# Performance work log

Measured on AMD Instinct MI355X. Metric: run time of the kernel, lower is better.

The kernel has to match this reference:

```python
"""Hybrid causal decoder trunk: 4 interleaved layers.

Layer i uses token mixer (i mod 2):
  even layers: multi-head latent attention (low-rank q and kv compression, decoupled rotary key)
  odd layers:  dilated sliding-window attention, three head groups with (window, dilation)
               pairs (128,1), (512,4), (2048,16), merged per position by softmax denominators.
Every layer: x += mixer(rmsnorm(x)); x += conv_ffn(rmsnorm(x)). Final rmsnorm.

Inputs:  x (BATCH, SEQ, D_MODEL) float32, positions (BATCH, SEQ) int32, plus weights.
Output:  (BATCH, SEQ, D_MODEL).
"""
import jax, jax.numpy as jnp
from jax import lax

D_MODEL = 2048
BATCH = 4
SEQ = 4096
DEPTH = 4

N_MIXERS = 2
N_MLA_LAYERS = (DEPTH + N_MIXERS - 1) // N_MIXERS
N_DIL_LAYERS = DEPTH // N_MIXERS

ROPE_THETA = 500000.0
NORM_EPS = 1e-6
ATTN_BLOCK = 128

MLA_HEADS = 16
MLA_Q_RANK = 512
MLA_KV_RANK = 512
MLA_NOPE = 128
MLA_ROPE = 64
MLA_V = 128

DIL_GROUPS = ((128, 1), (512, 4), (2048, 16))
DIL_HEADS = 16
DIL_HEAD_DIM = 128
DIL_ROT = DIL_HEAD_DIM // 4

FFN_HIDDEN = 5632
CONV_WIDTH = 3


def rms_norm(x, g):
    xf = x.astype(jnp.float32)
    y = xf * lax.rsqrt(jnp.mean(xf * xf, axis=-1, keepdims=True) + NORM_EPS)
    return (y * g.astype(jnp.float32)).astype(x.dtype)


def rope(x, positions):
    r = x.shape[-1]
    inv_freq = ROPE_THETA ** (-jnp.arange(0, r, 2, dtype=jnp.float32) / r)
    ang = positions.astype(jnp.float32)[..., None] * inv_freq
    cos = jnp.cos(ang)[:, :, None, :]
    sin = jnp.sin(ang)[:, :, None, :]
    xf = x.astype(jnp.float32)
    x1, x2 = xf[..., : r // 2], xf[..., r // 2:]
    out = jnp.concatenate([x1 * cos - x2 * sin, x2 * cos + x1 * sin], axis=-1)
    return out.astype(x.dtype)


def partial_rope(x, positions):
    return jnp.concatenate([rope(x[..., :DIL_ROT], positions), x[..., DIL_ROT:]], axis=-1)


def dense_causal_attention(q, k, v, scale):
    B, S, H, Dk = q.shape
    nb = S // ATTN_BLOCK
    qb = q.reshape(B, nb, ATTN_BLOCK, H, Dk).transpose(1, 0, 2, 3, 4)
    k_idx = jnp.arange(S)
    starts = jnp.arange(nb) * ATTN_BLOCK

    def one_block(args):
        q_blk, start = args
        s = jnp.einsum('bqhd,bkhd->bhqk', q_blk, k, preferred_element_type=jnp.float32) * scale
        q_idx = start + jnp.arange(ATTN_BLOCK)
        mask = k_idx[None, :] <= q_idx[:, None]
        s = jnp.where(mask, s, -jnp.inf)
        p = jax.nn.softmax(s, axis=-1).astype(v.dtype)
        return jnp.einsum('bhqk,bkhd->bqhd', p, v)

    out = lax.map(one_block, (qb, starts))
    return out.transpose(1, 0, 2, 3, 4).reshape(B, S, H, v.shape[-1])


def mla_mixer(h, positions, wq_a, q_norm, wq_b, wkv_a, kv_norm, wkv_b, wo):
    B, S, _ = h.shape
    q = (rms_norm(h @ wq_a, q_norm) @ wq_b).reshape(B, S, MLA_HEADS, MLA_NOPE + MLA_ROPE)
    q_nope, q_pe = q[..., :MLA_NOPE], rope(q[..., MLA_NOPE:], positions)
    kv_a = h @ wkv_a
    c_kv = kv_a[..., :MLA_KV_RANK]
    k_pe = rope(kv_a[..., None, MLA_KV_RANK:], positions)
    kv = (rms_norm(c_kv, kv_norm) @ wkv_b).reshape(B, S, MLA_HEADS, MLA_NOPE + MLA_V)
    k_nope, v = kv[..., :MLA_NOPE], kv[..., MLA_NOPE:]
    q_full = jnp.concatenate([q_nope, q_pe], axis=-1)
    k_full = jnp.concatenate(
        [k_nope, jnp.broadcast_to(k_pe, (B, S, MLA_HEADS, MLA_ROPE))], axis=-1)
    o = dense_causal_attention(q_full, k_full, v, (MLA_NOPE + MLA_ROPE) ** -0.5)
    return o.reshape(B, S, MLA_HEADS * MLA_V) @ wo


def dilated_group_attention(q, k, v, window, dilation, scale):
    """Causal dilated window: query t attends to t, t-d, t-2d, ..., t-window.
    Keys are gathered by stride (residue classes mod d), then a banded block
    window of span window//d is applied inside each residue class.
    Returns output (B, S, H, hd) and log softmax denominator (B, S, H)."""
    B, S, H, hd = q.shape
    span = window // dilation
    L = S // dilation
    nb = -(-L // ATTN_BLOCK)
    Lp = nb * ATTN_BLOCK
    Q = ATTN_BLOCK

    def to_residue(t):
        t = t.reshape(B, L, dilation, H, hd).transpose(0, 2, 1, 3, 4).reshape(B * dilation, L, H, hd)
        t = jnp.pad(t, ((0, 0), (0, Lp - L), (0, 0), (0, 0)))
        return t.reshape(B * dilation, nb, Q, H, hd)

    def with_prev(t):
        prev = jnp.pad(t[:, :-1], ((0, 0), (1, 0), (0, 0), (0, 0), (0, 0)))
        return jnp.concatenate([prev, t], axis=2)

    qr = to_residue(q)
    kb = with_prev(to_residue(k))
    vb = with_prev(to_residue(v))
    s = jnp.einsum('nbqhd,nbkhd->nbhqk', qr, kb, preferred_element_type=jnp.float32) * scale
    qi = jnp.arange(Q)[:, None]
    ki = jnp.arange(2 * Q)[None, :]
    dist = qi + Q - ki
    band = (dist >= 0) & (dist <= span)
    has_prev = (jnp.arange(nb) > 0)[:, None, None] | (ki >= Q)[None]
    mask = band[None] & has_prev
    s = jnp.where(mask[None, :, None], s, -jnp.inf)
    lse = jax.nn.logsumexp(s, axis=-1)
    p = jnp.exp(s - lse[..., None]).astype(v.dtype)
    o = jnp.einsum('nbhqk,nbkhd->nbqhd', p, vb)
    o = o.reshape(B * dilation, Lp, H, hd)[:, :L]
    o = o.reshape(B, dilation, L, H, hd).transpose(0, 2, 1, 3, 4).reshape(B, S, H, hd)
    lse = lse.transpose(0, 1, 3, 2).reshape(B * dilation, Lp, H)[:, :L]
    lse = lse.reshape(B, dilation, L, H).transpose(0, 2, 1, 3).reshape(B, S, H)
    return o, lse


def dilated_mixer(h, positions, w_in, wo):
    B, S, _ = h.shape
    G = len(DIL_GROUPS)
    qkv = (h @ w_in).reshape(B, S, G, 3, DIL_HEADS, DIL_HEAD_DIM)
    outs, lses = [], []
    for g, (window, dilation) in enumerate(DIL_GROUPS):
        q = partial_rope(qkv[:, :, g, 0], positions)
        k = partial_rope(qkv[:, :, g, 1], positions)
        v = qkv[:, :, g, 2]
        o, l = dilated_group_attention(q, k, v, window, dilation, DIL_HEAD_DIM ** -0.5)
        outs.append(o)
        lses.append(l)
    alpha = jax.nn.softmax(jnp.stack(lses), axis=0)
    o = jnp.einsum('gbsh,gbshd->bshd', alpha, jnp.stack(outs).astype(jnp.float32)).astype(h.dtype)
    return o.reshape(B, S, DIL_HEADS * DIL_HEAD_DIM) @ wo


def conv_ffn(h, w_up, conv_w, conv_b, w_down):
    S = h.shape[1]
    u = h @ w_up
    up = jnp.pad(u, ((0, 0), (CONV_WIDTH - 1, 0), (0, 0)))
    c = conv_b + up[:, 0:S] * conv_w[0]
    for j in range(1, CONV_WIDTH):
        c = c + up[:, j:j + S] * conv_w[j]
    gate, val = c[..., :FFN_HIDDEN], c[..., FFN_HIDDEN:]
    return (jax.nn.silu(gate) * val) @ w_down


def setup_inputs(seed: int = 0) -> dict:
    key = jax.random.key(seed)
    ks = iter(jax.random.split(key, 32))

    def w(shape, fan_in):
        return jax.random.normal(next(ks), shape, jnp.float32) * fan_in ** -0.5

    def gain(shape):
        return 1.0 + 0.01 * jax.random.normal(next(ks), shape, jnp.float32)

    NA, ND = N_MLA_LAYERS, N_DIL_LAYERS
    G = len(DIL_GROUPS)
    return {
        "x": jax.random.normal(next(ks), (BATCH, SEQ, D_MODEL), jnp.float32),
        "positions": jnp.broadcast_to(jnp.arange(SEQ, dtype=jnp.int32), (BATCH, SEQ)),
        "attn_norm": gain((DEPTH, D_MODEL)),
        "ffn_norm": gain((DEPTH, D_MODEL)),
        "final_norm": gain((D_MODEL,)),
        "mla_wq_a": w((NA, D_MODEL, MLA_Q_RANK), D_MODEL),
        "mla_q_norm": gain((NA, MLA_Q_RANK)),
        "mla_wq_b": w((NA, MLA_Q_RANK, MLA_HEADS * (MLA_NOPE + MLA_ROPE)), MLA_Q_RANK),
        "mla_wkv_a": w((NA, D_MODEL, MLA_KV_RANK + MLA_ROPE), D_MODEL),
        "mla_kv_norm": gain((NA, MLA_KV_RANK)),
        "mla_wkv_b": w((NA, MLA_KV_RANK, MLA_HEADS * (MLA_NOPE + MLA_V)), MLA_KV_RANK),
        "mla_wo": w((NA, MLA_HEADS * MLA_V, D_MODEL), MLA_HEADS * MLA_V),
        "dil_w_in": w((ND, D_MODEL, G * 3 * DIL_HEADS * DIL_HEAD_DIM), D_MODEL),
        "dil_wo": w((ND, DIL_HEADS * DIL_HEAD_DIM, D_MODEL), DIL_HEADS * DIL_HEAD_DIM),
        "ffn_w_up": w((DEPTH, D_MODEL, 2 * FFN_HIDDEN), D_MODEL),
        "ffn_conv_w": w((DEPTH, CONV_WIDTH, 2 * FFN_HIDDEN), CONV_WIDTH),
        "ffn_conv_b": 0.01 * jax.random.normal(next(ks), (DEPTH, 2 * FFN_HIDDEN), jnp.float32),
        "ffn_w_down": w((DEPTH, FFN_HIDDEN, D_MODEL), FFN_HIDDEN),
    }


def reference(x, positions, attn_norm, ffn_norm, final_norm,
              mla_wq_a, mla_q_norm, mla_wq_b, mla_wkv_a, mla_kv_norm, mla_wkv_b, mla_wo,
              dil_w_in, dil_wo,
              ffn_w_up, ffn_conv_w, ffn_conv_b, ffn_w_down):
    for i in range(DEPTH):
        h = rms_norm(x, attn_norm[i])
        j = i // N_MIXERS
        if i % N_MIXERS == 0:
            x = x + mla_mixer(h, positions, mla_wq_a[j], mla_q_norm[j], mla_wq_b[j],
                              mla_wkv_a[j], mla_kv_norm[j], mla_wkv_b[j], mla_wo[j])
        else:
            x = x + dilated_mixer(h, positions, dil_w_in[j], dil_wo[j])
        h = rms_norm(x, ffn_norm[i])
        x = x + conv_ffn(h, ffn_w_up[i], ffn_conv_w[i], ffn_conv_b[i], ffn_w_down[i])
    return rms_norm(x, final_norm)
```

## Files before the change

kernel.hip:

```cpp
#include <hip/hip_runtime.h>
#include <cstdio>
#include <cstdint>
namespace pg8 {
#define PG8_LAS __attribute__((address_space(3)))
typedef unsigned short bf16_t;
typedef short bf16x8 __attribute__((ext_vector_type(8)));
typedef float f32x4 __attribute__((ext_vector_type(4)));
typedef unsigned u32x4 __attribute__((ext_vector_type(4)));
constexpr int BM = 256, BK = 64, HALF = 128, HTB = HALF * BK * 2  , STAGE_BYTES = 8 * HTB, NXCD = 8, WGM = 8;

__host__ __device__ __forceinline__ int lds_byte(int r, int c) { const int st = (r >> 4) * 2 + (c >> 5), rr = r & 15, cc = c & 31, ob = rr * 64 + cc * 2; return st * 1024 + (ob ^ (((ob >> 9) & 1) << 5)); }
__host__ __device__ __forceinline__ void stage_rc(int b, int& R, int& C) { const int st = b / 1024, sb = b % 1024, swz = sb ^ (((sb >> 9) & 1) << 5); R = (st >> 1) * 16 + swz / 64; C = (st & 1) * 32 + (swz % 64) / 2; }
__host__ __device__ __forceinline__ int perm32(int rho) { const int n = rho >> 4, i = rho & 15; return 8 * (i >> 2) + 4 * n + (i & 3); }

struct Unit { int pm, pn; };
struct Gemm { const bf16_t* A; const bf16_t* Bt; int M, N, K; };

struct StaticOrder {
    int nM, nN, nwg, G, c;
    __host__ __device__ void init(int M, int N, int G_, int c_) { nM = M / BM; nN = N / BM; nwg = nM * nN; G = G_; c = c_; }
    __host__ __device__ __forceinline__ bool next(int i, Unit& u) const {
        const long L = (long)i * G + c; if (L >= nwg) return false;
        int wgid = (int)L; { const int q = nwg / NXCD, r = nwg % NXCD, xcd = wgid % NXCD, off = wgid / NXCD; wgid = (xcd < r ? xcd * (q + 1) : r * (q + 1) + (xcd - r) * q) + off; }
        const int nig = WGM * nN, gid = wgid / nig, fm = gid * WGM, gsz = (nM - fm) < WGM ? (nM - fm) : WGM;
// ... 82 lines not shown
#pragma unroll
            for (int m = 0; m < 4; ++m) { const size_t off = (size_t)(row0 + ai * HALF + m * 16) * ldc + col0;
#pragma unroll
                for (int bj = 0; bj < 2; ++bj) { f32x4 x0, x1; unpack8bf(bx[m][bj], x0, x1);
                    *(f32x4*)(out + off + bj * HALF) = x0 + acc[ai][bj][m][0]; *(f32x4*)(out + off + bj * HALF + 4) = x1 + acc[ai][bj][m][1]; } }
            asm volatile("" ::: "memory"); }
    }
};
struct EpiF32Scaled {
    PG8_NOPRE
    static constexpr bool PERM = false, AFTER_DRAIN = false;
    float* C; int ldc; const PG8_LAS float* rsl;
    __device__ __forceinline__ void operator()(const f32x4 (&acc)[2][2][4][2], const Unit& u, int wr, int wc, int fr, int fq, int ui) const {
        const int row0 = u.pm * BM + wr * 64 + fr, col0 = u.pn * BM + wc * 32 + 4 * fq;
        float r[2][4]; load_rs(r, rsl, wr, fr);
#pragma unroll
        for (int ai = 0; ai < 2; ++ai)
#pragma unroll
            for (int m = 0; m < 4; ++m) { float* rowp = C + (size_t)(row0 + ai * HALF + m * 16) * ldc + col0;
#pragma unroll
                for (int bj = 0; bj < 2; ++bj)
#pragma unroll
                    for (int n = 0; n < 2; ++n) *(f32x4*)(rowp + bj * HALF + n * 16) = acc[ai][bj][m][n] * r[ai][m]; }
    }
};

#define PG8_DPP(old_, src_, ctrl_) __uint_as_float((unsigned)__builtin_amdgcn_update_dpp((int)__float_as_uint(old_), (int)__float_as_uint(src_), (ctrl_), 0xF, 0xF, false))
struct EpiUpConv {
    static constexpr bool PERM = true, AFTER_DRAIN = false;
    bf16_t* ACT; float* HALO; float* FIX; const float* cw; const float* cb;
    PG8_LAS float* xh; PG8_LAS float* cwl; const PG8_LAS float* rsl;
    PG8_NOPRE
    __device__ __forceinline__ void operator()(const f32x4 (&acc_)[2][2][4][2], const Unit& u, int wr, int wc, int fr_, int fq_, int ui) const {
        int fr = fr_, fq = fq_; asm volatile("" : "+v"(fr), "+v"(fq));
        f32x4 (&acc)[2][2][4][2] = const_cast<f32x4 (&)[2][2][4][2]>(acc_);
        { float r[2][4]; load_rs(r, rsl, wr, fr);
#pragma unroll
          for (int ai = 0; ai < 2; ++ai)
#pragma unroll
            for (int bj = 0; bj < 2; ++bj)
#pragma unroll
                for (int m = 0; m < 4; ++m)
#pragma unroll
                    for (int n = 0; n < 2; ++n) acc[ai][bj][m][n] = acc[ai][bj][m][n] * r[ai][m]; }
        const int ch0 = 128 * u.pn + 32 * wc + 8 * fq;
        f32x4 wv = {0.f, 0.f, 0.f, 0.f};
// ... 38 lines not shown
                            c[bj][k] = W[3][k] + W[0][k] * t2 + W[1][k] * t1 + W[2][k] * cur; }
                        __builtin_amdgcn_sched_barrier(0);
                    }
                    const int row = u.pm * BM + ai * HALF + wr * 64 + m * 16 + fr;
                    if (ai == 0 && m == 0 && wr == 0 && fixtile && fr < 2) {
                        float* fp = FIX + ((size_t)u.pm * 2 + fr) * 11264 + ch0 + n * 4;
                        *(f32x4*)fp = c[0]; *(f32x4*)(fp + 5632) = c[1];
                    } else {
                        f32x4 a;
#pragma unroll
                        for (int k = 0; k < 4; ++k) { const float g = c[0][k]; a[k] = g * __builtin_amdgcn_rcpf(1.0f + __builtin_amdgcn_exp2f(-1.4426950408889634f * g)) * c[1][k]; }
                        u32x2 w; w.x = cvt_pk_bf16(a[0], a[1]); w.y = cvt_pk_bf16(a[2], a[3]);
                        *(u32x2*)(ACT + (size_t)row * 5632 + ch0 + n * 4) = w;
                    }
                    asm volatile("" ::: "memory"); __builtin_amdgcn_sched_barrier(0);
                }
        }
    }
};
struct EpiKpe {
    PG8_NOPRE
    static constexpr bool PERM = true, AFTER_DRAIN = false;
    bf16_t* KPE; const float* cosT; const float* sinT; const PG8_LAS float* rsl;
    __device__ __forceinline__ void operator()(const f32x4 (&acc)[2][2][4][2], const Unit& u, int wr, int wc, int fr, int fq, int ui) const {
        if (wc != 0) return;
        const int row0 = u.pm * BM + wr * 64 + fr, i0 = 8 * fq;
        float r[2][4]; load_rs(r, rsl, wr, fr);
#pragma unroll
        for (int ai = 0; ai < 2; ++ai)
#pragma unroll
            for (int m = 0; m < 4; ++m) { const int row = row0 + ai * HALF + m * 16;
                const f32x4 c0 = *(const f32x4*)(cosT + (size_t)row * 32 + i0), c1 = *(const f32x4*)(cosT + (size_t)row * 32 + i0 + 4);
                const f32x4 s0 = *(const f32x4*)(sinT + (size_t)row * 32 + i0), s1 = *(const f32x4*)(sinT + (size_t)row * 32 + i0 + 4);
                const f32x4 x1a = acc[ai][0][m][0] * r[ai][m], x1b = acc[ai][0][m][1] * r[ai][m], x2a = acc[ai][1][m][0] * r[ai][m], x2b = acc[ai][1][m][1] * r[ai][m];
                const f32x4 y1a = x1a * c0 - x2a * s0, y1b = x1b * c1 - x2b * s1, y2a = x2a * c0 + x1a * s0, y2b = x2b * c1 + x1b * s1;
                bf16_t* dst = KPE + (size_t)row * 64 + i0;
                *(u32x4*)dst = pack8bf(y1a, y1b); *(u32x4*)(dst + 32) = pack8bf(y2a, y2b); }
    }
};
struct OneUnit { int pm, pn;
    __device__ __forceinline__ bool next(int i, Unit& u) const { if (i) return false; u.pm = pm; u.pn = pn; return true; }
    __device__ __forceinline__ void a_ready(const Unit&) const {}
    __device__ __forceinline__ void done(const Unit&) const {}
};
struct EpiKvMla {
    PG8_NOPRE
    static constexpr bool PERM = true, AFTER_DRAIN = false;
    bf16_t* KH; bf16_t* VH;
    __device__ __forceinline__ void operator()(const f32x4 (&acc)[2][2][4][2], const Unit& u, int wr, int wc, int fr, int fq, int ui) const {
        const int row0 = u.pm * BM + wr * 64 + fr, dim0 = wc * 32 + 8 * fq;
#pragma unroll
        for (int ai = 0; ai < 2; ++ai)
#pragma unroll
            for (int m = 0; m < 4; ++m) { const int row = row0 + ai * HALF + m * 16, b = row >> 12, s = row & 4095;
                const size_t o = (((size_t)b * 16 + u.pn) * 4096 + s) * 128 + dim0;
                *(u32x4*)(KH + o) = pack8bf(acc[ai][0][m][0], acc[ai][0][m][1]); *(u32x4*)(VH + o) = pack8bf(acc[ai][1][m][0], acc[ai][1][m][1]); }
    }
};
struct EpiQMla {
    PG8_NOPRE
    static constexpr bool PERM = true, AFTER_DRAIN = false;
    bf16_t* Q; const float* cosT; const float* sinT;
    __device__ __forceinline__ void operator()(const f32x4 (&acc)[2][2][4][2], const Unit& u, int wr, int wc, int fr, int fq, int ui) const {
        const int row0 = u.pm * BM + wr * 64 + fr;
        if (u.pn < 8) {
            const int col0 = u.pn * BM + wc * 32 + 8 * fq;
#pragma unroll
            for (int ai = 0; ai < 2; ++ai)
#pragma unroll
                for (int m = 0; m < 4; ++m) { bf16_t* rowp = Q + (size_t)(row0 + ai * HALF + m * 16) * 3072 + col0;
#pragma unroll
                    for (int bj = 0; bj < 2; ++bj) *(u32x4*)(rowp + bj * HALF) = pack8bf(acc[ai][bj][m][0], acc[ai][bj][m][1]); }
        } else {
            const int head = 4 * (u.pn - 8) + wc, i0 = 8 * fq;
#pragma unroll
            for (int ai = 0; ai < 2; ++ai)
#pragma unroll
                for (int m = 0; m < 4; ++m) { const int row = row0 + ai * HALF + m * 16;
                    const f32x4 c0 = *(const f32x4*)(cosT + (size_t)row * 32 + i0), c1 = *(const f32x4*)(cosT + (size_t)row * 32 + i0 + 4);
                    const f32x4 s0 = *(const f32x4*)(sinT + (size_t)row * 32 + i0), s1 = *(const f32x4*)(sinT + (size_t)row * 32 + i0 + 4);
                    const f32x4 x1a = acc[ai][0][m][0], x1b = acc[ai][0][m][1], x2a = acc[ai][1][m][0], x2b = acc[ai][1][m][1];
                    const f32x4 y1a = x1a * c0 - x2a * s0, y1b = x1b * c1 - x2b * s1, y2a = x2a * c0 + x1a * s0, y2b = x2b * c1 + x1b * s1;
                    bf16_t* dst = Q + (size_t)row * 3072 + 2048 + head * 64 + i0;
                    *(u32x4*)dst = pack8bf(y1a, y1b); *(u32x4*)(dst + 32) = pack8bf(y2a, y2b); }
        }
    }
};
struct EpiQkvDil {
    PG8_NOPRE
    static constexpr bool PERM = true, AFTER_DRAIN = false;
    bf16_t* O; const float* cosT; const float* sinT; const PG8_LAS float* rsl;
    __device__ __forceinline__ void operator()(const f32x4 (&acc)[2][2][4][2], const Unit& u, int wr, int wc, int fr, int fq, int ui) const {
        const int row0 = u.pm * BM + wr * 64 + fr;
        const int g = u.pn / 24, rem = u.pn - g * 24, t = rem >> 3, T = rem & 7, sh = 2 * g;
        float r[2][4]; load_rs(r, rsl, wr, fr);
        const size_t plane = ((size_t)(g * 3 + t) * 16 + 2 * T) * 4;
        if (t == 2 || wc != 0) {
            const int dim0 = wc * 32 + 8 * fq;
#pragma unroll
            for (int ai = 0; ai < 2; ++ai)
#pragma unroll
                for (int m = 0; m < 4; ++m) { const int row = row0 + ai * HALF + m * 16, b = row >> 12, s = row & 4095, sp = ((s & ((1 << sh) - 1)) << (12 - sh)) + (s >> sh);
#pragma unroll
                    for (int bj = 0; bj < 2; ++bj) *(u32x4*)(O + ((plane + bj * 4 + b) * 4096 + sp) * 128 + dim0) = pack8bf(acc[ai][bj][m][0] * r[ai][m], acc[ai][bj][m][1] * r[ai][m]); }
// ... 347 lines not shown
}
#undef LDG
#undef VMW
#undef SLOAD_H
#undef SWRITE_HK
#undef SWRITE_HV
#undef SWRITE_H
#undef KSWZ
#undef SBAR
}
constexpr int NWAVES = 8;
constexpr int BATCH = 4, SEQ = 4096, DM = 2048, M = BATCH * SEQ;
constexpr int NQKVA = 1280;
constexpr int NQB = 3072, NKVB = 4096, NDIL = 18432, FF = 5632, NUP = 2 * FF;
constexpr float EPS = 1e-6f;
constexpr size_t MiB = (size_t)1 << 20;
constexpr size_t WS_CTL = 0, CTL_ZERO_BYTES = 64 * 1024;
constexpr size_t WS_COSM = 1 * MiB, WS_SINM = 3 * MiB, WS_COSD = 5 * MiB, WS_SIND = 6 * MiB;
constexpr size_t WS_WMLA = 8 * MiB, WMLA_STRIDE = 20 * MiB, WMLA_QKVA = 0, WMLA_QB = 5 * MiB, WMLA_KVB = 8 * MiB, WMLA_WO = 12 * MiB;
constexpr size_t WS_WDIL = WS_WMLA + 2 * WMLA_STRIDE, WDIL_STRIDE = 80 * MiB, WDIL_IN = 0, WDIL_WO = 72 * MiB;
constexpr size_t WS_WFFN = WS_WDIL + 2 * WDIL_STRIDE, WFFN_STRIDE = 66 * MiB, WFFN_UP = 0, WFFN_DOWN = 44 * MiB;
constexpr size_t WS_H = WS_WFFN + 4 * WFFN_STRIDE;
constexpr size_t WS_S = WS_H + 64 * MiB;
constexpr size_t S_QKVA = 0, S_QN = 80 * MiB, S_CKVN = 96 * MiB, S_KPE = 112 * MiB, S_Q = 114 * MiB, S_KV = 210 * MiB, S_AO_MLA = 338 * MiB;
constexpr size_t S_QKV = 0, S_OG = 576 * MiB, S_LSE = 768 * MiB, S_AO_DIL = 771 * MiB;
constexpr size_t S_U = 0, S_ACT = 352 * MiB;
constexpr size_t WS_HALO = WS_S + 835 * MiB, WS_FIX = WS_HALO + 6 * MiB;
constexpr size_t WS_PS = WS_FIX + 6 * MiB, PS_STRIDE = 2 * MiB;
constexpr size_t WS_END = WS_PS + 8 * PS_STRIDE;
static_assert(WS_H == 472 * MiB && WS_END == 1399 * MiB, "d_ws map");
constexpr int CW_BAR = 4096;
constexpr int RING_OFF = 0, RING_BYTES = 131072, LDSCTL_OFF = RING_BYTES, MISC_OFF = LDSCTL_OFF + 320, XH_OFF = RING_BYTES + 1024  , CWL_OFF = XH_OFF + 6144  , RSL_OFF = CWL_OFF + 4096  , LDS_BYTES = 163840;
static_assert(CWL_OFF + 8192 <= LDS_BYTES, "LDS map");
static_assert(att::LDS_BYTES <= RING_BYTES && pg8::STAGE_BYTES <= RING_BYTES, "LDS map");

#define GAS __attribute__((address_space(1)))
#define LAS __attribute__((address_space(3)))
typedef unsigned short bf16;
typedef unsigned v4u __attribute__((ext_vector_type(4)));
typedef unsigned v2u __attribute__((ext_vector_type(2)));
typedef float f32x4 __attribute__((ext_vector_type(4)));
typedef GAS unsigned gu32;
#define RLX_AGENT __ATOMIC_RELAXED, __HIP_MEMORY_SCOPE_AGENT
#define LDS_WAIT() asm volatile("s_waitcnt lgkmcnt(0)" ::: "memory")
__device__ __forceinline__ unsigned pk2(float lo, float hi) { return pg8::cvt_pk_bf16(lo, hi); }
__device__ __forceinline__ float bf_lo(unsigned w) { return __uint_as_float(w << 16); }
__device__ __forceinline__ float bf_hi(unsigned w) { return __uint_as_float(w & 0xffff0000u); }

#define XB_TMO      128
#define XB_XCNT(j)  (256  + 64 * (j))
#define XB_XSUB(j)  (1280 + 64 * (j))
#define XB_XGEN(j)  (2304 + 64 * (j))
#define XB_TOP      3328
#define XB_TOPGEN   3392
#define XCD_BAR_WORDS 3456
// ... 148 lines not shown
        f32x4 v[8]; float s = 0.f;
#pragma unroll
        for (int j = 0; j < 8; ++j) { v[j] = xr[64 * j]; s += dot4(v[j]); }
        const float r = 1.0f / sqrtf(wave_sum(s) * (1.0f / DM) + EPS);
#pragma unroll
        for (int j = 0; j < 8; ++j) xr[64 * j] = (v[j] * r) * g[j];
    }
}

__device__ __forceinline__ void p0_prologue(Frame& F) {
    LANE_IDS();
    LAS float* scr = (LAS float*)(F.lds + RING_OFF + wave * 16384);
    const int gw = F.vcu * NWAVES + wave, NGW = F.G * NWAVES;
    unsigned char* ws = F.wsb;
    constexpr int I0 = 32 * 16, I1 = 32 * 18, I2 = 8 * 96, I3 = 8 * 128, I4 = 32 * 64, I5 = 32 * 576, I6 = 32 * 64, I7 = 32 * 352, I8 = 88 * 64;
    constexpr int NITEMS = 2 * (I0 + I1 + I2 + I3 + I4 + I5 + I6) + 4 * (I7 + I8);
    for (int it = gw; it < NITEMS; it += NGW) {
        int r = it;
        if (r < 2 * I5) { const int l = r / I5; p0_transpose_item<2, true>((const float*)karg(12) + (size_t)l * DM * NDIL, (const float*)karg(2) + (2 * l + 1) * DM, DM, NDIL, (bf16*)(ws + WS_WDIL + l * WDIL_STRIDE + WDIL_IN), 0, scr, r - l * I5, lane); continue; } r -= 2 * I5;
        if (r < 4 * I7) { const int l = r / I7; p0_transpose_item<4, true>((const float*)karg(14) + (size_t)l * DM * NUP, (const float*)karg(3) + l * DM, DM, NUP, (bf16*)(ws + WS_WFFN + l * WFFN_STRIDE + WFFN_UP), 0, scr, r - l * I7, lane); continue; } r -= 4 * I7;
        if (r < 4 * I8) { const int l = r / I8; p0_transpose_item<0, false>((const float*)karg(17) + (size_t)l * FF * DM, nullptr, FF, DM, (bf16*)(ws + WS_WFFN + l * WFFN_STRIDE + WFFN_DOWN), 0, scr, r - l * I8, lane); continue; } r -= 4 * I8;
        if (r < 2 * I6) { const int l = r / I6; p0_transpose_item<0, false>((const float*)karg(13) + (size_t)l * DM * DM, nullptr, DM, DM, (bf16*)(ws + WS_WDIL + l * WDIL_STRIDE + WDIL_WO), 0, scr, r - l * I6, lane); continue; } r -= 2 * I6;
        if (r < 2 * I4) { const int l = r / I4; p0_transpose_item<0, false>((const float*)karg(11) + (size_t)l * DM * DM, nullptr, DM, DM, (bf16*)(ws + WS_WMLA + l * WMLA_STRIDE + WMLA_WO), 0, scr, r - l * I4, lane); continue; } r -= 2 * I4;
        if (r < 2 * I3) { const int l = r / I3; p0_transpose_item<0, false>((const float*)karg(10) + (size_t)l * 512 * NKVB, nullptr, 512, NKVB, (bf16*)(ws + WS_WMLA + l * WMLA_STRIDE + WMLA_KVB), 0, scr, r - l * I3, lane); continue; } r -= 2 * I3;
        if (r < 2 * I2) { const int l = r / I2; p0_transpose_item<1, false>((const float*)karg(7) + (size_t)l * 512 * NQB, nullptr, 512, NQB, (bf16*)(ws + WS_WMLA + l * WMLA_STRIDE + WMLA_QB), 0, scr, r - l * I2, lane); continue; } r -= 2 * I2;
        if (r < 2 * I1) { const int l = r / I1; p0_transpose_item<3, true>((const float*)karg(8) + (size_t)l * DM * 576, (const float*)karg(2) + (2 * l) * DM, DM, 576, (bf16*)(ws + WS_WMLA + l * WMLA_STRIDE + WMLA_QKVA), 512, scr, r - l * I1, lane); continue; } r -= 2 * I1;
        { const int l = r / I0; p0_transpose_item<0, true>((const float*)karg(5) + (size_t)l * DM * 512, (const float*)karg(2) + (2 * l) * DM, DM, 512, (bf16*)(ws + WS_WMLA + l * WMLA_STRIDE + WMLA_QKVA), 0, scr, r - l * I0, lane); }
    }
    const int gt = F.vcu * (NWAVES * 64) + tid, NGT = F.G * NWAVES * 64;
    for (int i = gt; i < 2 * 192 * DM / 8; i += NGT) { const int l = i / (192 * DM / 8), e = i - l * (192 * DM / 8), rr = e / (DM / 8), cc = e - rr * (DM / 8), row = rr < 96 ? 1056 + rr : 1184 + (rr - 96);
        *((GAS v4u*)(ws + WS_WMLA + l * WMLA_STRIDE + WMLA_QKVA + (size_t)row * DM * 2) + cc) = (v4u){0u, 0u, 0u, 0u}; }
    const int* pos = (const int*)karg(1);
    for (int i = gt; i < M * 32; i += NGT) { const int row = i >> 5, k = i & 31;
        const double rev = (double)pos[row] * kRopeRev[k]; const float fr = (float)(rev - __builtin_rint(rev));
        const float c = __builtin_amdgcn_cosf(fr), s = __builtin_amdgcn_sinf(fr);
        ((float*)(ws + WS_COSM))[i] = c; ((float*)(ws + WS_SINM))[i] = s;
        if ((k & 1) == 0) { ((float*)(ws + WS_COSD))[row * 16 + (k >> 1)] = c; ((float*)(ws + WS_SIND))[row * 16 + (k >> 1)] = s; } }
    { const int gwv = F.vcu * NWAVES + wave, NGWv = F.G * NWAVES; const float* x = (const float*)karg(0); bf16* XB = (bf16*)(ws + WS_H); float* ps0 = (float*)(ws + WS_PS);
      for (int m = gwv; m < M; m += NGWv) {
        const GAS f32x4* xr = (const GAS f32x4*)(x + (size_t)m * DM) + lane; f32x4 v[8]; float s = 0.f;
#pragma unroll
        for (int j = 0; j < 8; ++j) { v[j] = xr[64 * j]; s += dot4(v[j]); }
        s = wave_sum(s);
        GAS v2u* o8 = (GAS v2u*)(XB + (size_t)m * DM) + lane;
#pragma unroll
        for (int j = 0; j < 8; ++j) { v2u w; w.x = pk2(v[j].x, v[j].y); w.y = pk2(v[j].z, v[j].w); o8[64 * j] = w; }
        if (lane < 32) ps0[(size_t)m * 32 + lane] = lane == 0 ? s : 0.f; } }
}

__device__ __forceinline__ void mla_mid(Frame& F, int j) {
    LANE_IDS();
    const int gw = ((int)blockIdx.x - 64) * NWAVES + wave, NGW = (F.G - 64) * NWAVES;
    unsigned char* ws = F.wsb;
    const float* qkva = (const float*)(ws + WS_S + S_QKVA);
    bf16* QN = (bf16*)(ws + WS_S + S_QN); bf16* CK = (bf16*)(ws + WS_S + S_CKVN);
    const float* gq = (const float*)karg(6) + j * 512; const float* gk = (const float*)karg(9) + j * 512;
    f32x4 g1[2], g2[2];
#pragma unroll
    for (int t = 0; t < 2; ++t) { g1[t] = *(const f32x4*)(gq + 4 * lane + 256 * t); g2[t] = *(const f32x4*)(gk + 4 * lane + 256 * t); }
    for (int m = gw; m < M; m += NGW) {
        const float* row = qkva + (size_t)m * NQKVA;
        f32x4 a[2], c[2];
#pragma unroll
        for (int t = 0; t < 2; ++t) { a[t] = *(const GAS f32x4*)(row + 4 * lane + 256 * t); c[t] = *(const GAS f32x4*)(row + 512 + 4 * lane + 256 * t); }
        const float ra = 1.0f / sqrtf(wave_sum(dot4(a[0]) + dot4(a[1])) * (1.0f / 512) + EPS);
        const float rc = 1.0f / sqrtf(wave_sum(dot4(c[0]) + dot4(c[1])) * (1.0f / 512) + EPS);
#pragma unroll
        for (int t = 0; t < 2; ++t) { const f32x4 y = (a[t] * ra) * g1[t], z = (c[t] * rc) * g2[t]; v2u w;
            w.x = pk2(y.x, y.y); w.y = pk2(y.z, y.w); *((GAS v2u*)(QN + (size_t)m * 512 + 256 * t) + lane) = w;
            w.x = pk2(z.x, z.y); w.y = pk2(z.z, z.w); *((GAS v2u*)(CK + (size_t)m * 512 + 256 * t) + lane) = w; }
    }
}

__device__ __forceinline__ void dil_merge(Frame& F) {
    LANE_IDS();
    const int gw = F.vcu * NWAVES + wave, NGW = F.G * NWAVES;
    unsigned char* ws = F.wsb;
    const bf16* OG = (const bf16*)(ws + WS_S + S_OG); const float* LSE = (const float*)(ws + WS_S + S_LSE); bf16* AO = (bf16*)(ws + WS_S + S_AO_DIL);
    for (int m = gw; m < M; m += NGW) {
        const int b = m >> 12, s = m & (SEQ - 1);
        const size_t sp0 = s, sp1 = (size_t)(s & 3) * (SEQ / 4) + (s >> 2), sp2 = (size_t)(s & 15) * (SEQ / 16) + (s >> 4);
#pragma unroll
        for (int j = 0; j < 4; ++j) { const int col = 8 * lane + 512 * j, head = col >> 7, dim = col & 127;
            const size_t r0 = ((size_t)(0 * 16 + head) * BATCH + b) * SEQ + sp0, r1 = ((size_t)(1 * 16 + head) * BATCH + b) * SEQ + sp1, r2 = ((size_t)(2 * 16 + head) * BATCH + b) * SEQ + sp2;
            const float l0 = LSE[r0], l1 = LSE[r1], l2 = LSE[r2];
            const float mx = fmaxf(l0, fmaxf(l1, l2)); float e0 = __expf(l0 - mx), e1 = __expf(l1 - mx), e2 = __expf(l2 - mx);
            const float inv = 1.0f / (e0 + e1 + e2); e0 *= inv; e1 *= inv; e2 *= inv;
            const v4u a = *(const GAS v4u*)(OG + r0 * 128 + dim), bb = *(const GAS v4u*)(OG + r1 * 128 + dim), c = *(const GAS v4u*)(OG + r2 * 128 + dim);
            v4u w;
#pragma unroll
            for (int q = 0; q < 4; ++q) w[q] = pk2(e0 * bf_lo(a[q]) + e1 * bf_lo(bb[q]) + e2 * bf_lo(c[q]), e0 * bf_hi(a[q]) + e1 * bf_hi(bb[q]) + e2 * bf_hi(c[q]));
            *(GAS v4u*)(AO + (size_t)m * DM + col) = w; }
    }
}

__device__ __forceinline__ void ffn_fixup(Frame& F, int layer, int pm) {
// ... 7 lines not shown
#pragma unroll
        for (int e = 0; e < 8; e += 4) {
            f32x4 cg = *(const GAS f32x4*)(FIX + ((size_t)pm * 2 + rs) * NUP + ch + e), cv = *(const GAS f32x4*)(FIX + ((size_t)pm * 2 + rs) * NUP + FF + ch + e);
            const f32x4 u1g = *(const GAS f32x4*)(HALO + ((size_t)(pm - 1) * 2 + 1) * NUP + ch + e), u1v = *(const GAS f32x4*)(HALO + ((size_t)(pm - 1) * 2 + 1) * NUP + FF + ch + e);
            const f32x4 u2g = *(const GAS f32x4*)(HALO + ((size_t)(pm - 1) * 2 + 0) * NUP + ch + e), u2v = *(const GAS f32x4*)(HALO + ((size_t)(pm - 1) * 2 + 0) * NUP + FF + ch + e);
            const f32x4 w0g = *(const f32x4*)(cw + ch + e), w0v = *(const f32x4*)(cw + FF + ch + e), w1g = *(const f32x4*)(cw + NUP + ch + e), w1v = *(const f32x4*)(cw + NUP + FF + ch + e);
            if (rs == 0) { cg = cg + w1g * u1g + w0g * u2g; cv = cv + w1v * u1v + w0v * u2v; } else { cg = cg + w0g * u1g; cv = cv + w0v * u1v; }
#pragma unroll
            for (int k = 0; k < 4; ++k) o[e + k] = cg[k] * __builtin_amdgcn_rcpf(1.0f + __builtin_amdgcn_exp2f(-1.4426950408889634f * cg[k])) * cv[k]; }
        v4u w; w.x = pk2(o[0], o[1]); w.y = pk2(o[2], o[3]); w.z = pk2(o[4], o[5]); w.w = pk2(o[6], o[7]);
        *(GAS v4u*)(ACT + ((size_t)pm * 256 + rs) * FF + ch) = w; }
}

__device__ __forceinline__ void row_scale_table(Frame& F, const float* ps, int pm) {
    LANE_IDS();
    LAS float* rsl = (LAS float*)(F.lds + RSL_OFF);
    if (tid < 256) { const GAS f32x4* p = (const GAS f32x4*)(ps + ((size_t)pm * 256 + tid) * 32); float s = 0.f;
#pragma unroll
        for (int i = 0; i < 8; ++i) { const f32x4 a = p[i]; s += (a.x + a.y) + (a.z + a.w); }
        rsl[tid] = __builtin_amdgcn_rsqf(s * (1.0f / DM) + EPS); }
    __syncthreads();
}

struct MlaRef {
    const bf16* Q; const bf16* KV; const bf16* KPE; bf16* AO; int vcu;
    __device__ __forceinline__ att::BlockRef operator()(int i) const {
        const int I = vcu + 256 * (i >> 1), bh = I >> 3, x = I & 7, qb = (i & 1) ? 15 - x : x, b = bh >> 4, h = bh & 15;
        const size_t row0 = (size_t)b * SEQ + (size_t)qb * 256;
        att::BlockRef r; r.Q = Q + row0 * NQB + h * 128; r.Qpe = Q + row0 * NQB + 2048 + h * 64;
        r.K = KV + (size_t)bh * SEQ * 128; r.V = r.K + (size_t)M * DM; r.Kpe = KPE + (size_t)b * SEQ * 64;
        r.O = AO + row0 * DM + h * 128; r.Lse = nullptr; r.P0 = qb * 256; return r;
    }
};
struct DilRef {
    const bf16* QKV; bf16* OG; float* LSE; int vcu, g;
    __device__ __forceinline__ att::BlockRef operator()(int i) const {
        const int I = vcu + 256 * i, sh = 2 * g, d = 1 << sh, nqbs = 4 - sh;
        const int seq = I >> nqbs, qb = I & ((1 << nqbs) - 1), h = seq & 15, br = seq >> 4, rr = br & (d - 1), b = br >> sh;
        const size_t sp0 = (size_t)rr * (SEQ >> sh), spq = sp0 + (size_t)qb * 256;
        const size_t hb = ((size_t)(g * 3) * 16 + h) * BATCH + b, tstep = (size_t)16 * BATCH * SEQ * 128;
        att::BlockRef r; r.Q = QKV + (hb * SEQ + spq) * 128; r.Qpe = nullptr; r.Kpe = nullptr;
        r.K = QKV + tstep + (hb * SEQ + sp0) * 128; r.V = r.K + tstep;
        const size_t ob = ((size_t)g * 16 + h) * BATCH + b;
        r.O = OG + (ob * SEQ + spq) * 128; r.Lse = LSE + ob * SEQ + spq; r.P0 = qb * 256; return r;
    }
};
template <bool PE, bool SK, bool LSE, bool EARLY, class RefFn>
__device__ __forceinline__ void attn_run(char* lds, const att::Prm& P, int n, const RefFn& ref) {
    att::BlockRef cur = ref(0); att::Seam<PE> S;
    att::swa_prime<PE>(cur, P, lds, S);
    for (int i = 0;; ++i) {
        const bool last = i + 1 >= n;
        const att::BlockRef nxt = last ? cur : ref(i + 1);
        att::swa_block<PE, SK, LSE, EARLY>(cur, nxt, P, lds, S);
        if (last) break;
        cur = nxt;
    }
}

struct Args { const void* in[18]; float* out; unsigned char* ws; };
__global__ void __launch_bounds__(NWAVES * 64, 2) fwd_kernel(Args args) {
// ... 9 lines not shown
    for (int u = threadIdx.x; u < (LDS_BYTES - LDSCTL_OFF) / 4; u += NWAVES * 64) ((LAS unsigned*)(F.lds + LDSCTL_OFF))[u] = 0u;
    __syncthreads();
    XcdBarrier bar = xcd_barrier_post((unsigned*)(F.ctl + CW_BAR), F.MISC + 8);
#define GRID_BAR() xcd_barrier(bar)
    typedef pg8::StaticOrder SO;
#define GEMMR(EpiT, Aptr, Bptr, N_, K_, Eobj, REP_) do { pg8::Gemm g_{(const bf16*)(Aptr), (const bf16*)(Bptr), M, (N_), (K_)}; SO S_; S_.init(M, (N_), F.G, (int)blockIdx.x); \
        pg8::gemm_phase<EpiT, SO, true, true, REP_>(F.lds + RING_OFF, g_, S_, (Eobj)); } while (0)
#define GEMM(EpiT, Aptr, Bptr, N_, K_, Eobj) GEMMR(EpiT, Aptr, Bptr, N_, K_, Eobj, 1)

    bf16* H = (bf16*)(ws + WS_H);
    const float* cosM = (const float*)(ws + WS_COSM); const float* sinM = (const float*)(ws + WS_SINM);
    const float* cosD = (const float*)(ws + WS_COSD); const float* sinD = (const float*)(ws + WS_SIND);

    p0_prologue(F);
    GRID_BAR();

#define PSP(i) ((float*)(ws + WS_PS + (size_t)(i) * PS_STRIDE))
    const PG8_LAS float* rsl = (const PG8_LAS float*)(F.lds + RSL_OFF);
    const int my_pm = 8 * ((int)blockIdx.x & 7) + (((int)blockIdx.x >> 3) & 7);
    for (int j = 0; j < 2; ++j) {
        {
            RELAUNDER();
            const unsigned char* wl = ws + WS_WMLA + j * WMLA_STRIDE;
            float* QKVA = (float*)(ws + WS_S + S_QKVA); bf16* QN = (bf16*)(ws + WS_S + S_QN); bf16* CK = (bf16*)(ws + WS_S + S_CKVN); bf16* KPE = (bf16*)(ws + WS_S + S_KPE);
            bf16* Q = (bf16*)(ws + WS_S + S_Q); bf16* KV = (bf16*)(ws + WS_S + S_KV); bf16* AO = (bf16*)(ws + WS_S + S_AO_MLA);
            row_scale_table(F, PSP(4 * j), my_pm);
            { pg8::EpiF32Scaled E{QKVA, NQKVA, rsl}; GEMM(pg8::EpiF32Scaled, H, wl + WMLA_QKVA, 1024, DM, E); }
            GRID_BAR();
            if (blockIdx.x < 64) {
                row_scale_table(F, PSP(4 * j), (int)blockIdx.x);
                pg8::Gemm g_{(const bf16*)H, (const bf16*)(wl + WMLA_QKVA), M, NQKVA, DM}; pg8::OneUnit S_{(int)blockIdx.x, 4}; pg8::EpiKpe E{KPE, cosM, sinM, rsl};
                pg8::gemm_phase<pg8::EpiKpe, pg8::OneUnit, true, true>(F.lds + RING_OFF, g_, S_, E);
            } else mla_mid(F, j);
            GRID_BAR();
            { pg8::EpiQMla E{Q, cosM, sinM}; GEMM(pg8::EpiQMla, QN, wl + WMLA_QB, NQB, 512, E); }
            { pg8::EpiKvMla E{KV, KV + (size_t)M * DM}; GEMM(pg8::EpiKvMla, CK, wl + WMLA_KVB, NKVB, 512, E); }
            GRID_BAR();
            RELAUNDER();
            { att::Prm P{NQB, 128, DM, NQB, 64, 0, SEQ, SEQ, 0.07216878364870322f};
              MlaRef R{Q, KV, KPE, AO, F.vcu};
              attn_run<true, false, false, false>((char*)lds + RING_OFF, P, 4, R);
            }
            GRID_BAR();
            if (j == 0) { pg8::EpiResB<true> E{(const float*)karg(0), H, PSP(1), DM}; GEMM(pg8::EpiResB<true>, AO, wl + WMLA_WO, DM, DM, E); }
            else { pg8::EpiResB<false> E{nullptr, H, PSP(5), DM}; GEMM(pg8::EpiResB<false>, AO, wl + WMLA_WO, DM, DM, E); }
            GRID_BAR();
        }
        {
            RELAUNDER();
            const int layer = 2 * j; const unsigned char* wl = ws + WS_WFFN + layer * WFFN_STRIDE;
            bf16* ACT = (bf16*)(ws + WS_S + S_ACT);
            row_scale_table(F, PSP(1 + 4 * j), my_pm);
            { pg8::EpiUpConv E{ACT, (float*)(ws + WS_HALO), (float*)(ws + WS_FIX), (const float*)karg(15) + (size_t)layer * 3 * NUP, (const float*)karg(16) + (size_t)layer * NUP,
                               (PG8_LAS float*)(F.lds + XH_OFF), (PG8_LAS float*)(F.lds + CWL_OFF), rsl};
              GEMM(pg8::EpiUpConv, H, wl + WFFN_UP, NUP, DM, E); }
            GRID_BAR();
            { SO S_; S_.init(M, DM, F.G, (int)blockIdx.x); pg8::Unit u_; for (int i = 0; S_.next(i, u_); ++i) ffn_fixup(F, layer, u_.pm);
              asm volatile("s_waitcnt vmcnt(0)" ::: "memory"); __syncthreads(); }
            { pg8::EpiResB<false> E{nullptr, H, PSP(2 + 4 * j), DM}; GEMM(pg8::EpiResB<false>, ACT, wl + WFFN_DOWN, DM, FF, E); }
// ... 68 lines not shown
```

Before: 9.110 ms.

## Fuse MLA latent RMSNorm into GEMM epilogues and drop a grid barrier

The q/kv-compression GEMM epilogue now writes bf16 latents directly and emits partial sums of squares. The follow-up q_b/kv_b GEMMs apply the RMSNorm row scale in their epilogues, and the norm gammas are folded into the transposed weights. This removes the fp32 QKVA round trip, the separate mla_mid normalization pass and one grid barrier. The rope-key GEMM runs in the same phase as statically assigned per-block panels. The dilated-attention query-block order is also rotated per iteration for load balance. The risk is that the static panel assignment is imbalanced, and the unnormalized latents are rounded to bf16 before the scale is applied.

```diff
diff --git a/kernel.hip b/kernel.hip
--- a/kernel.hip
+++ b/kernel.hip
@@ -128,6 +128,27 @@
                 for (int bj = 0; bj < 2; ++bj)
 #pragma unroll
                     for (int n = 0; n < 2; ++n) *(f32x4*)(rowp + bj * HALF + n * 16) = acc[ai][bj][m][n] * r[ai][m]; }
+    }
+};
+
+struct EpiQaCkv {
+    PG8_NOPRE
+    static constexpr bool PERM = true, AFTER_DRAIN = false;
+    bf16_t* QA; bf16_t* CK; float* pq; const PG8_LAS float* rsl;
+    __device__ __forceinline__ void operator()(const f32x4 (&acc)[2][2][4][2], const Unit& u, int wr, int wc, int fr_, int fq_, int ui) const {
+        int fr = fr_, fq = fq_; asm volatile("" : "+v"(fr), "+v"(fq));
+        const int row0 = u.pm * BM + wr * 64 + fr, col0 = (u.pn & 1) * BM + wc * 32 + 8 * fq;
+        bf16_t* D = u.pn < 2 ? QA : CK;
+        float r[2][4]; load_rs(r, rsl, wr, fr);
+#pragma unroll
+        for (int ai = 0; ai < 2; ++ai)
+#pragma unroll
+            for (int m = 0; m < 4; ++m) { const int row = row0 + ai * HALF + m * 16; float q = 0.f;
+#pragma unroll
+                for (int bj = 0; bj < 2; ++bj) { const f32x4 o0 = acc[ai][bj][m][0] * r[ai][m], o1 = acc[ai][bj][m][1] * r[ai][m]; q += sq4(o0) + sq4(o1);
+                    *(u32x4*)(D + (size_t)row * 512 + col0 + bj * HALF) = pack8bf(o0, o1); }
+                q = sum_fq(q);
+                if (fq == 0) pq[(size_t)row * 16 + u.pn * 4 + wc] = q; }
     }
 };
 
@@ -212,7 +233,8 @@
     PG8_NOPRE
     static constexpr bool PERM = true, AFTER_DRAIN = false;
     bf16_t* KPE; const float* cosT; const float* sinT; const PG8_LAS float* rsl;
-    __device__ __forceinline__ void operator()(const f32x4 (&acc)[2][2][4][2], const Unit& u, int wr, int wc, int fr, int fq, int ui) const {
+    __device__ __forceinline__ void operator()(const f32x4 (&acc)[2][2][4][2], const Unit& u, int wr, int wc, int fr_, int fq_, int ui) const {
+        int fr = fr_, fq = fq_; asm volatile("" : "+v"(fr), "+v"(fq));
         if (wc != 0) return;
         const int row0 = u.pm * BM + wr * 64 + fr, i0 = 8 * fq;
         float r[2][4]; load_rs(r, rsl, wr, fr);
@@ -228,6 +250,11 @@
                 *(u32x4*)dst = pack8bf(y1a, y1b); *(u32x4*)(dst + 32) = pack8bf(y2a, y2b); }
     }
 };
+struct PanelUnits { int pm, pn0, n;
+    __device__ __forceinline__ bool next(int i, Unit& u) const { if (i >= n) return false; u.pm = pm; u.pn = pn0 + i; return true; }
+    __device__ __forceinline__ void a_ready(const Unit&) const {}
+    __device__ __forceinline__ void done(const Unit&) const {}
+};
 struct OneUnit { int pm, pn;
     __device__ __forceinline__ bool next(int i, Unit& u) const { if (i) return false; u.pm = pm; u.pn = pn; return true; }
     __device__ __forceinline__ void a_ready(const Unit&) const {}
@@ -236,23 +263,27 @@
 struct EpiKvMla {
     PG8_NOPRE
     static constexpr bool PERM = true, AFTER_DRAIN = false;
-    bf16_t* KH; bf16_t* VH;
-    __device__ __forceinline__ void operator()(const f32x4 (&acc)[2][2][4][2], const Unit& u, int wr, int wc, int fr, int fq, int ui) const {
+    bf16_t* KH; bf16_t* VH; const PG8_LAS float* rsl;
+    __device__ __forceinline__ void operator()(const f32x4 (&acc)[2][2][4][2], const Unit& u, int wr, int wc, int fr_, int fq_, int ui) const {
+        int fr = fr_, fq = fq_; asm volatile("" : "+v"(fr), "+v"(fq));
         const int row0 = u.pm * BM + wr * 64 + fr, dim0 = wc * 32 + 8 * fq;
+        float r[2][4]; load_rs(r, rsl, wr, fr);
 #pragma unroll
         for (int ai = 0; ai < 2; ++ai)
 #pragma unroll
             for (int m = 0; m < 4; ++m) { const int row = row0 + ai * HALF + m * 16, b = row >> 12, s = row & 4095;
                 const size_t o = (((size_t)b * 16 + u.pn) * 4096 + s) * 128 + dim0;
-                *(u32x4*)(KH + o) = pack8bf(acc[ai][0][m][0], acc[ai][0][m][1]); *(u32x4*)(VH + o) = pack8bf(acc[ai][1][m][0], acc[ai][1][m][1]); }
+                *(u32x4*)(KH + o) = pack8bf(acc[ai][0][m][0] * r[ai][m], acc[ai][0][m][1] * r[ai][m]); *(u32x4*)(VH + o) = pack8bf(acc[ai][1][m][0] * r[ai][m], acc[ai][1][m][1] * r[ai][m]); }
     }
 };
 struct EpiQMla {
     PG8_NOPRE
     static constexpr bool PERM = true, AFTER_DRAIN = false;
-    bf16_t* Q; const float* cosT; const float* sinT;
-    __device__ __forceinline__ void operator()(const f32x4 (&acc)[2][2][4][2], const Unit& u, int wr, int wc, int fr, int fq, int ui) const {
+    bf16_t* Q; const float* cosT; const float* sinT; const PG8_LAS float* rsl;
+    __device__ __forceinline__ void operator()(const f32x4 (&acc)[2][2][4][2], const Unit& u, int wr, int wc, int fr_, int fq_, int ui) const {
+        int fr = fr_, fq = fq_; asm volatile("" : "+v"(fr), "+v"(fq));
         const int row0 = u.pm * BM + wr * 64 + fr;
+        float r[2][4]; load_rs(r, rsl, wr, fr);
         if (u.pn < 8) {
             const int col0 = u.pn * BM + wc * 32 + 8 * fq;
 #pragma unroll
@@ -260,7 +291,7 @@
 #pragma unroll
                 for (int m = 0; m < 4; ++m) { bf16_t* rowp = Q + (size_t)(row0 + ai * HALF + m * 16) * 3072 + col0;
 #pragma unroll
-                    for (int bj = 0; bj < 2; ++bj) *(u32x4*)(rowp + bj * HALF) = pack8bf(acc[ai][bj][m][0], acc[ai][bj][m][1]); }
+                    for (int bj = 0; bj < 2; ++bj) *(u32x4*)(rowp + bj * HALF) = pack8bf(acc[ai][bj][m][0] * r[ai][m], acc[ai][bj][m][1] * r[ai][m]); }
         } else {
             const int head = 4 * (u.pn - 8) + wc, i0 = 8 * fq;
 #pragma unroll
@@ -269,7 +300,7 @@
                 for (int m = 0; m < 4; ++m) { const int row = row0 + ai * HALF + m * 16;
                     const f32x4 c0 = *(const f32x4*)(cosT + (size_t)row * 32 + i0), c1 = *(const f32x4*)(cosT + (size_t)row * 32 + i0 + 4);
                     const f32x4 s0 = *(const f32x4*)(sinT + (size_t)row * 32 + i0), s1 = *(const f32x4*)(sinT + (size_t)row * 32 + i0 + 4);
-                    const f32x4 x1a = acc[ai][0][m][0], x1b = acc[ai][0][m][1], x2a = acc[ai][1][m][0], x2b = acc[ai][1][m][1];
+                    const f32x4 x1a = acc[ai][0][m][0] * r[ai][m], x1b = acc[ai][0][m][1] * r[ai][m], x2a = acc[ai][1][m][0] * r[ai][m], x2b = acc[ai][1][m][1] * r[ai][m];
                     const f32x4 y1a = x1a * c0 - x2a * s0, y1b = x1b * c1 - x2b * s1, y2a = x2a * c0 + x1a * s0, y2b = x2b * c1 + x1b * s1;
                     bf16_t* dst = Q + (size_t)row * 3072 + 2048 + head * 64 + i0;
                     *(u32x4*)dst = pack8bf(y1a, y1b); *(u32x4*)(dst + 32) = pack8bf(y2a, y2b); }
@@ -663,7 +694,7 @@
 constexpr size_t WS_WFFN = WS_WDIL + 2 * WDIL_STRIDE, WFFN_STRIDE = 66 * MiB, WFFN_UP = 0, WFFN_DOWN = 44 * MiB;
 constexpr size_t WS_H = WS_WFFN + 4 * WFFN_STRIDE;
 constexpr size_t WS_S = WS_H + 64 * MiB;
-constexpr size_t S_QKVA = 0, S_QN = 80 * MiB, S_CKVN = 96 * MiB, S_KPE = 112 * MiB, S_Q = 114 * MiB, S_KV = 210 * MiB, S_AO_MLA = 338 * MiB;
+constexpr size_t S_PQ = 0  , S_QN = 80 * MiB, S_CKVN = 96 * MiB, S_KPE = 112 * MiB, S_Q = 114 * MiB, S_KV = 210 * MiB, S_AO_MLA = 338 * MiB;
 constexpr size_t S_QKV = 0, S_OG = 576 * MiB, S_LSE = 768 * MiB, S_AO_DIL = 771 * MiB;
 constexpr size_t S_U = 0, S_ACT = 352 * MiB;
 constexpr size_t WS_HALO = WS_S + 835 * MiB, WS_FIX = WS_HALO + 6 * MiB;
@@ -671,7 +702,7 @@
 constexpr size_t WS_END = WS_PS + 8 * PS_STRIDE;
 static_assert(WS_H == 472 * MiB && WS_END == 1399 * MiB, "d_ws map");
 constexpr int CW_BAR = 4096;
-constexpr int RING_OFF = 0, RING_BYTES = 131072, LDSCTL_OFF = RING_BYTES, MISC_OFF = LDSCTL_OFF + 320, XH_OFF = RING_BYTES + 1024  , CWL_OFF = XH_OFF + 6144  , RSL_OFF = CWL_OFF + 4096  , LDS_BYTES = 163840;
+constexpr int RING_OFF = 0, RING_BYTES = 131072, LDSCTL_OFF = RING_BYTES, MISC_OFF = LDSCTL_OFF + 320, XH_OFF = RING_BYTES + 1024  , CWL_OFF = XH_OFF + 6144  , RSL_OFF = CWL_OFF + 4096  , RSQ_OFF = RSL_OFF + 1024  , LDS_BYTES = 163840;
 static_assert(CWL_OFF + 8192 <= LDS_BYTES, "LDS map");
 static_assert(att::LDS_BYTES <= RING_BYTES && pg8::STAGE_BYTES <= RING_BYTES, "LDS map");
 
@@ -866,8 +897,8 @@
         if (r < 4 * I8) { const int l = r / I8; p0_transpose_item<0, false>((const float*)karg(17) + (size_t)l * FF * DM, nullptr, FF, DM, (bf16*)(ws + WS_WFFN + l * WFFN_STRIDE + WFFN_DOWN), 0, scr, r - l * I8, lane); continue; } r -= 4 * I8;
         if (r < 2 * I6) { const int l = r / I6; p0_transpose_item<0, false>((const float*)karg(13) + (size_t)l * DM * DM, nullptr, DM, DM, (bf16*)(ws + WS_WDIL + l * WDIL_STRIDE + WDIL_WO), 0, scr, r - l * I6, lane); continue; } r -= 2 * I6;
         if (r < 2 * I4) { const int l = r / I4; p0_transpose_item<0, false>((const float*)karg(11) + (size_t)l * DM * DM, nullptr, DM, DM, (bf16*)(ws + WS_WMLA + l * WMLA_STRIDE + WMLA_WO), 0, scr, r - l * I4, lane); continue; } r -= 2 * I4;
-        if (r < 2 * I3) { const int l = r / I3; p0_transpose_item<0, false>((const float*)karg(10) + (size_t)l * 512 * NKVB, nullptr, 512, NKVB, (bf16*)(ws + WS_WMLA + l * WMLA_STRIDE + WMLA_KVB), 0, scr, r - l * I3, lane); continue; } r -= 2 * I3;
-        if (r < 2 * I2) { const int l = r / I2; p0_transpose_item<1, false>((const float*)karg(7) + (size_t)l * 512 * NQB, nullptr, 512, NQB, (bf16*)(ws + WS_WMLA + l * WMLA_STRIDE + WMLA_QB), 0, scr, r - l * I2, lane); continue; } r -= 2 * I2;
+        if (r < 2 * I3) { const int l = r / I3; p0_transpose_item<0, true>((const float*)karg(10) + (size_t)l * 512 * NKVB, (const float*)karg(9) + l * 512, 512, NKVB, (bf16*)(ws + WS_WMLA + l * WMLA_STRIDE + WMLA_KVB), 0, scr, r - l * I3, lane); continue; } r -= 2 * I3;
+        if (r < 2 * I2) { const int l = r / I2; p0_transpose_item<1, true>((const float*)karg(7) + (size_t)l * 512 * NQB, (const float*)karg(6) + l * 512, 512, NQB, (bf16*)(ws + WS_WMLA + l * WMLA_STRIDE + WMLA_QB), 0, scr, r - l * I2, lane); continue; } r -= 2 * I2;
         if (r < 2 * I1) { const int l = r / I1; p0_transpose_item<3, true>((const float*)karg(8) + (size_t)l * DM * 576, (const float*)karg(2) + (2 * l) * DM, DM, 576, (bf16*)(ws + WS_WMLA + l * WMLA_STRIDE + WMLA_QKVA), 512, scr, r - l * I1, lane); continue; } r -= 2 * I1;
         { const int l = r / I0; p0_transpose_item<0, true>((const float*)karg(5) + (size_t)l * DM * 512, (const float*)karg(2) + (2 * l) * DM, DM, 512, (bf16*)(ws + WS_WMLA + l * WMLA_STRIDE + WMLA_QKVA), 0, scr, r - l * I0, lane); }
     }
@@ -892,30 +923,6 @@
         if (lane < 32) ps0[(size_t)m * 32 + lane] = lane == 0 ? s : 0.f; } }
 }
 
-__device__ __forceinline__ void mla_mid(Frame& F, int j) {
-    LANE_IDS();
-    const int gw = ((int)blockIdx.x - 64) * NWAVES + wave, NGW = (F.G - 64) * NWAVES;
-    unsigned char* ws = F.wsb;
-    const float* qkva = (const float*)(ws + WS_S + S_QKVA);
-    bf16* QN = (bf16*)(ws + WS_S + S_QN); bf16* CK = (bf16*)(ws + WS_S + S_CKVN);
-    const float* gq = (const float*)karg(6) + j * 512; const float* gk = (const float*)karg(9) + j * 512;
-    f32x4 g1[2], g2[2];
-#pragma unroll
-    for (int t = 0; t < 2; ++t) { g1[t] = *(const f32x4*)(gq + 4 * lane + 256 * t); g2[t] = *(const f32x4*)(gk + 4 * lane + 256 * t); }
-    for (int m = gw; m < M; m += NGW) {
-        const float* row = qkva + (size_t)m * NQKVA;
-        f32x4 a[2], c[2];
-#pragma unroll
-        for (int t = 0; t < 2; ++t) { a[t] = *(const GAS f32x4*)(row + 4 * lane + 256 * t); c[t] = *(const GAS f32x4*)(row + 512 + 4 * lane + 256 * t); }
-        const float ra = 1.0f / sqrtf(wave_sum(dot4(a[0]) + dot4(a[1])) * (1.0f / 512) + EPS);
-        const float rc = 1.0f / sqrtf(wave_sum(dot4(c[0]) + dot4(c[1])) * (1.0f / 512) + EPS);
-#pragma unroll
-        for (int t = 0; t < 2; ++t) { const f32x4 y = (a[t] * ra) * g1[t], z = (c[t] * rc) * g2[t]; v2u w;
-            w.x = pk2(y.x, y.y); w.y = pk2(y.z, y.w); *((GAS v2u*)(QN + (size_t)m * 512 + 256 * t) + lane) = w;
-            w.x = pk2(z.x, z.y); w.y = pk2(z.z, z.w); *((GAS v2u*)(CK + (size_t)m * 512 + 256 * t) + lane) = w; }
-    }
-}
-
 __device__ __forceinline__ void dil_merge(Frame& F) {
     LANE_IDS();
     const int gw = F.vcu * NWAVES + wave, NGW = F.G * NWAVES;
@@ -969,6 +976,16 @@
     __syncthreads();
 }
 
+__device__ __forceinline__ void row_scale_table2(Frame& F, const float* pq, int pm) {
+    LANE_IDS();
+    LAS float* rsq = (LAS float*)(F.lds + RSQ_OFF);
+    if (tid < 256) { const GAS f32x4* p = (const GAS f32x4*)(pq + ((size_t)pm * 256 + tid) * 16);
+        const f32x4 a = p[0], b = p[1], c = p[2], d = p[3];
+        rsq[tid] = __builtin_amdgcn_rsqf((((a.x + a.y) + (a.z + a.w)) + ((b.x + b.y) + (b.z + b.w))) * (1.0f / 512) + EPS);
+        rsq[256 + tid] = __builtin_amdgcn_rsqf((((c.x + c.y) + (c.z + c.w)) + ((d.x + d.y) + (d.z + d.w))) * (1.0f / 512) + EPS); }
+    __syncthreads();
+}
+
 struct MlaRef {
     const bf16* Q; const bf16* KV; const bf16* KPE; bf16* AO; int vcu;
     __device__ __forceinline__ att::BlockRef operator()(int i) const {
@@ -983,7 +1000,7 @@
     const bf16* QKV; bf16* OG; float* LSE; int vcu, g;
     __device__ __forceinline__ att::BlockRef operator()(int i) const {
         const int I = vcu + 256 * i, sh = 2 * g, d = 1 << sh, nqbs = 4 - sh;
-        const int seq = I >> nqbs, qb = I & ((1 << nqbs) - 1), h = seq & 15, br = seq >> 4, rr = br & (d - 1), b = br >> sh;
+        const int seq = I >> nqbs, qb = (I + ((i << nqbs) >> 2)) & ((1 << nqbs) - 1), h = seq & 15, br = seq >> 4, rr = br & (d - 1), b = br >> sh;
         const size_t sp0 = (size_t)rr * (SEQ >> sh), spq = sp0 + (size_t)qb * 256;
         const size_t hb = ((size_t)(g * 3) * 16 + h) * BATCH + b, tstep = (size_t)16 * BATCH * SEQ * 128;
         att::BlockRef r; r.Q = QKV + (hb * SEQ + spq) * 128; r.Qpe = nullptr; r.Kpe = nullptr;
@@ -1039,19 +1056,20 @@
         {
             RELAUNDER();
             const unsigned char* wl = ws + WS_WMLA + j * WMLA_STRIDE;
-            float* QKVA = (float*)(ws + WS_S + S_QKVA); bf16* QN = (bf16*)(ws + WS_S + S_QN); bf16* CK = (bf16*)(ws + WS_S + S_CKVN); bf16* KPE = (bf16*)(ws + WS_S + S_KPE);
+            float* PQ = (float*)(ws + WS_S + S_PQ); bf16* QN = (bf16*)(ws + WS_S + S_QN); bf16* CK = (bf16*)(ws + WS_S + S_CKVN); bf16* KPE = (bf16*)(ws + WS_S + S_KPE);
             bf16* Q = (bf16*)(ws + WS_S + S_Q); bf16* KV = (bf16*)(ws + WS_S + S_KV); bf16* AO = (bf16*)(ws + WS_S + S_AO_MLA);
             row_scale_table(F, PSP(4 * j), my_pm);
-            { pg8::EpiF32Scaled E{QKVA, NQKVA, rsl}; GEMM(pg8::EpiF32Scaled, H, wl + WMLA_QKVA, 1024, DM, E); }
+            { pg8::EpiQaCkv E{QN, CK, PQ, rsl}; GEMM(pg8::EpiQaCkv, H, wl + WMLA_QKVA, 1024, DM, E); }
             GRID_BAR();
-            if (blockIdx.x < 64) {
-                row_scale_table(F, PSP(4 * j), (int)blockIdx.x);
-                pg8::Gemm g_{(const bf16*)H, (const bf16*)(wl + WMLA_QKVA), M, NQKVA, DM}; pg8::OneUnit S_{(int)blockIdx.x, 4}; pg8::EpiKpe E{KPE, cosM, sinM, rsl};
-                pg8::gemm_phase<pg8::EpiKpe, pg8::OneUnit, true, true>(F.lds + RING_OFF, g_, S_, E);
-            } else mla_mid(F, j);
-            GRID_BAR();
-            { pg8::EpiQMla E{Q, cosM, sinM}; GEMM(pg8::EpiQMla, QN, wl + WMLA_QB, NQB, 512, E); }
-            { pg8::EpiKvMla E{KV, KV + (size_t)M * DM}; GEMM(pg8::EpiKvMla, CK, wl + WMLA_KVB, NKVB, 512, E); }
+            row_scale_table2(F, PQ, my_pm);
+            { const int slot = (int)blockIdx.x >> 6; const PG8_LAS float* rsq = (const PG8_LAS float*)(F.lds + RSQ_OFF);
+              if (slot == 0) { pg8::Gemm g_{(const bf16*)H, (const bf16*)(wl + WMLA_QKVA), M, NQKVA, DM}; pg8::OneUnit S_{my_pm, 4}; pg8::EpiKpe E{KPE, cosM, sinM, rsl};
+                  pg8::gemm_phase<pg8::EpiKpe, pg8::OneUnit, true, true>(F.lds + RING_OFF, g_, S_, E); }
+              if (slot < 2) { pg8::Gemm g_{(const bf16*)QN, (const bf16*)(wl + WMLA_QB), M, NQB, 512}; pg8::PanelUnits S_{my_pm, slot ? 4 : 0, slot ? 8 : 4}; pg8::EpiQMla E{Q, cosM, sinM, rsq};
+                  pg8::gemm_phase<pg8::EpiQMla, pg8::PanelUnits, true, true>(F.lds + RING_OFF, g_, S_, E); }
+              else { pg8::Gemm g_{(const bf16*)CK, (const bf16*)(wl + WMLA_KVB), M, NKVB, 512}; pg8::PanelUnits S_{my_pm, 8 * (slot - 2), 8}; pg8::EpiKvMla E{KV, KV + (size_t)M * DM, rsq + 256};
+                  pg8::gemm_phase<pg8::EpiKvMla, pg8::PanelUnits, true, true>(F.lds + RING_OFF, g_, S_, E); }
+            }
             GRID_BAR();
             RELAUNDER();
             { att::Prm P{NQB, 128, DM, NQB, 64, 0, SEQ, SEQ, 0.07216878364870322f};
```

Result: no change. 9.052 ms (-0.6%).
